# Optimization experiments

Measured on AMD Instinct MI355X. Metric: run time of the kernel, lower is better.

The kernel has to match this reference:

```python
import math
import jax, jax.numpy as jnp
from jax import lax
import numpy as np

D_MODEL = 2048
BATCH = 16
SEQ = 256
DEPTH = 4
DEC_BATCH = 4
DEC_SEQ = 1024
PAST_LEN = 512

GRID_W = 64
N_MIXERS = 4
N_LAYERS_A = (DEPTH + N_MIXERS - 1) // N_MIXERS
N_LAYERS_B = (DEPTH + N_MIXERS - 2) // N_MIXERS
N_LAYERS_C = (DEPTH + N_MIXERS - 3) // N_MIXERS
N_LAYERS_D = (DEPTH + N_MIXERS - 4) // N_MIXERS
D_FF = 4 * D_MODEL
N_MOD = 6
RMS_EPS = 1e-6
ROPE_THETA = 10000.0
Q_BLOCK = 128

A_HEADS = 16
A_HALF_DIM = D_MODEL // A_HEADS // 2
A_V_DIM = 2 * A_HALF_DIM

B_HEADS = 8
B_DK = D_MODEL // 2 // B_HEADS
B_DV = D_MODEL // B_HEADS
B_CHUNK = 64
B_IN = 2 * B_HEADS * B_DK + 2 * B_HEADS * B_DV + 4 * B_HEADS

C_HEADS = 16
C_HEAD_DIM = D_MODEL // C_HEADS
NA_ROWS_MAX = 8
NA_COLS = 16
NA_QCOLS = 16
NA_KCOLS = 32

D_HEADS = 32
D_KV_HEADS = 8
D_GROUP = D_HEADS // D_KV_HEADS
D_HEAD_DIM = D_MODEL // D_HEADS
WINDOW = 128


def rmsnorm(x, g):
    xf = x.astype(jnp.float32)
    y = xf * lax.rsqrt(jnp.mean(xf * xf, axis=-1, keepdims=True) + RMS_EPS)
    return (y * g.astype(jnp.float32)).astype(x.dtype)


def adaln_in(x, g, shift, scale):
    return rmsnorm(x, g) * (1.0 + scale) + shift


def modulation(cvec, w, b):
    m = (jax.nn.silu(cvec) @ w + b)[:, None, :]
    return jnp.split(m, N_MOD, axis=-1)


def sqrelu_mlp(h, w1, w2):
    return jnp.square(jax.nn.relu(h @ w1)) @ w2


def rope_half(x, pos):
    half = x.shape[-1] // 2
    inv = ROPE_THETA ** (-jnp.arange(half, dtype=jnp.float32) / half)
    ang = pos.astype(jnp.float32)[:, None] * inv
    ang = ang.reshape((pos.shape[0],) + (1,) * (x.ndim - 3) + (half,))
    cos, sin = jnp.cos(ang).astype(x.dtype), jnp.sin(ang).astype(x.dtype)
    x1, x2 = x[..., :half], x[..., half:]
    return jnp.concatenate([x1 * cos - x2 * sin, x1 * sin + x2 * cos], axis=-1)


def axial_rope(x):
    t = jnp.arange(x.shape[1])
    d = x.shape[-1] // 2
    return jnp.concatenate([rope_half(x[..., :d], t // GRID_W), rope_half(x[..., d:], t % GRID_W)], axis=-1)


def map_query_blocks(fn, q):
    B, T = q.shape[:2]
    nb = T // Q_BLOCK
    qb = jnp.swapaxes(q.reshape((B, nb, Q_BLOCK) + q.shape[2:]), 0, 1)
    out = lax.map(fn, (qb, jnp.arange(nb)))
    return jnp.swapaxes(out, 0, 1).reshape((B, T) + out.shape[3:])


def softmax_attn_block(qb, k, v):
    s = jnp.einsum('bqhd,bkhd->bhqk', qb, k, preferred_element_type=jnp.float32) * (qb.shape[-1] ** -0.5)
    p = jax.nn.softmax(s, axis=-1)
    return jnp.einsum('bhqk,bkhd->bqhd', p.astype(v.dtype), v)


def diff_split(h, w_in):
    B, T, _ = h.shape
    q, k, v = jnp.split(h @ w_in, 3, axis=-1)
    return (q.reshape(B, T, A_HEADS, 2, A_HALF_DIM), k.reshape(B, T, A_HEADS, 2, A_HALF_DIM),
            v.reshape(B, T, A_HEADS, A_V_DIM))


def diff_lambda(lam_p, lam_init):
    lp = lam_p.astype(jnp.float32)
    return jnp.exp(jnp.sum(lp[0] * lp[1], -1)) - jnp.exp(jnp.sum(lp[2] * lp[3], -1)) + lam_init


def diff_core(qb, k, v, lam):
    s = jnp.einsum('bqhjd,bkhjd->bhjqk', qb, k, preferred_element_type=jnp.float32) * (A_HALF_DIM ** -0.5)
    p = jax.nn.softmax(s, axis=-1)
    a = p[:, :, 0] - lam[None, :, None, None] * p[:, :, 1]
    return jnp.einsum('bhqk,bkhd->bqhd', a.astype(v.dtype), v)


def diff_out(o, subln, lam_init, w_out):
    B, T = o.shape[:2]
    return (rmsnorm(o, subln) * (1.0 - lam_init)).reshape(B, T, -1) @ w_out


def diff_attn_context(h, w_in, w_out, lam_p, subln, lam_init):
    B, T, _ = h.shape
    q, k, v = diff_split(h, w_in)
    lam = diff_lambda(lam_p, lam_init)
    o = map_query_blocks(lambda a: diff_core(a[0], k, v, lam), q)
    return diff_out(o, subln, lam_init, w_out), k.reshape(B, T, A_HEADS, A_V_DIM), v


def diff_attn_latent(h, ck, cv, w_in, w_out, lam_p, subln, lam_init):
    B, T, _ = h.shape
    q, k, v = diff_split(h, w_in)
    q, k = axial_rope(q), axial_rope(k)
    kk = jnp.concatenate([ck.reshape(B, ck.shape[1], A_HEADS, 2, A_HALF_DIM).astype(k.dtype), k], axis=1)
    vv = jnp.concatenate([cv.astype(v.dtype), v], axis=1)
    lam = diff_lambda(lam_p, lam_init)
    o = map_query_blocks(lambda a: diff_core(a[0], kk, vv, lam), q)
    return diff_out(o, subln, lam_init, w_out)


def mlstm_chunked(q, k, v, ig, lf, C0, n0, m0):
    B, T = q.shape[:2]
    L = B_CHUNK
    nc = T // L

    def to_chunks(a):
        return jnp.swapaxes(a.reshape((B, nc, L) + a.shape[2:]), 0, 1)

    xs = (to_chunks(q), to_chunks(k), to_chunks(v), to_chunks(ig), to_chunks(lf))
    causal = jnp.tril(jnp.ones((L, L), dtype=bool))

    def step(carry, xc):
        C, n, m = carry
        qc, kc, vc, ic, fc = xc
        b = jnp.cumsum(fc, axis=1)
        dm = b[:, :, None, :] - b[:, None, :, :] + ic[:, None, :, :]
        dm = jnp.where(causal[None, :, :, None], dm, -jnp.inf)
        inter = b + m[:, None, :]
        m_t = jnp.maximum(inter, jnp.max(dm, axis=2))
        w = jnp.exp(dm - m_t[:, :, None, :])
        a_in = jnp.exp(inter - m_t)
        sw = jnp.einsum('bthd,bshd->btsh', qc, kc, preferred_element_type=jnp.float32) * w
        num = (jnp.einsum('btsh,bshv->bthv', sw, vc, preferred_element_type=jnp.float32)
               + a_in[..., None] * jnp.einsum('bhvd,bthd->bthv', C, qc, preferred_element_type=jnp.float32))
        den = jnp.sum(sw, axis=2) + a_in * jnp.einsum('bhd,bthd->bth', n, qc, preferred_element_type=jnp.float32)
        h = num / jnp.maximum(jnp.abs(den), jnp.exp(-m_t))[..., None]
        wl, al = w[:, -1], a_in[:, -1]
        C_new = al[..., None, None] * C + jnp.einsum('bsh,bshv,bshd->bhvd', wl, vc, kc, preferred_element_type=jnp.float32)
        n_new = al[..., None] * n + jnp.einsum('bsh,bshd->bhd', wl, kc, preferred_element_type=jnp.float32)
        return (C_new, n_new, m_t[:, -1]), h

    init = (C0.astype(jnp.float32), n0.astype(jnp.float32), m0.astype(jnp.float32))
    (C, n, m), hs = lax.scan(step, init, xs)
    hs = jnp.swapaxes(hs, 0, 1).reshape(B, T, B_HEADS, B_DV)
    return hs, C, n, m


def mlstm_proj(h, w_in, gate_bias):
    B, T, _ = h.shape
    qk, vd = B_HEADS * B_DK, B_HEADS * B_DV
    q, k, v, o, g = jnp.split(h @ w_in, [qk, 2 * qk, 2 * qk + vd, 2 * qk + 2 * vd], axis=-1)
    q = q.reshape(B, T, B_HEADS, B_DK) * (B_DK ** -0.5)
    k = k.reshape(B, T, B_HEADS, B_DK)
    v = v.reshape(B, T, B_HEADS, B_DV)
    g = g.astype(jnp.float32).reshape(B, T, 4, B_HEADS) + gate_bias.astype(jnp.float32)
    return q, k, v, o, g


def _rev(a, d):
    return a if d == 0 else jnp.flip(a, axis=1)


def mlstm_bidir(q, k, v, g, C0, n0, m0):
    hsum, Cs, ns, ms = 0.0, [], [], []
    for d in range(2):
        ig = g[:, :, 2 * d]
        lf = jax.nn.log_sigmoid(g[:, :, 2 * d + 1])
        hd, Cd, nd, md = mlstm_chunked(_rev(q, d), _rev(k, d), _rev(v, d), _rev(ig, d), _rev(lf, d),
                                       C0[:, d], n0[:, d], m0[:, d])
        hsum = hsum + _rev(hd, d)
        Cs.append(Cd); ns.append(nd); ms.append(md)
    return hsum, jnp.stack(Cs, axis=1), jnp.stack(ns, axis=1), jnp.stack(ms, axis=1)


def mlstm_out(hsum, o, norm_w, w_out):
    B, T = hsum.shape[:2]
    hn = rmsnorm(hsum.astype(o.dtype), norm_w.reshape(B_HEADS, B_DV))
    return (hn.reshape(B, T, -1) * jax.nn.sigmoid(o)) @ w_out


def mlstm_context(h, w_in, gate_bias, norm_w, w_out):
    B = h.shape[0]
    q, k, v, o, g = mlstm_proj(h, w_in, gate_bias)
    C0 = jnp.zeros((B, 2, B_HEADS, B_DV, B_DK), jnp.float32)
    n0 = jnp.zeros((B, 2, B_HEADS, B_DK), jnp.float32)
    m0 = jnp.zeros((B, 2, B_HEADS), jnp.float32)
    hsum, C, n, m = mlstm_bidir(q, k, v, g, C0, n0, m0)
    return mlstm_out(hsum, o, norm_w, w_out), C, n, m


def mlstm_latent(h, C0, n0, m0, w_in, gate_bias, norm_w, w_out):
    q, k, v, o, g = mlstm_proj(h, w_in, gate_bias)
    hsum, _, _, _ = mlstm_bidir(q, k, v, g, C0, n0, m0)
    return mlstm_out(hsum, o, norm_w, w_out)


def na_split(h, w_in):
    B, T, _ = h.shape
    q, k, v = jnp.split(h @ w_in, 3, axis=-1)
    return tuple(a.reshape(B, T, C_HEADS, C_HEAD_DIM) for a in (q, k, v))


def na_context(h, w_in, w_out):
    B, T, _ = h.shape
    q, k, v = na_split(h, w_in)
    o = map_query_blocks(lambda a: softmax_attn_block(a[0], k, v), q)
    return o.reshape(B, T, -1) @ w_out, k, v


def na_latent(h, ck, cv, w_in, w_out, rpb):
    B, T, _ = h.shape
    rows = T // GRID_W
    kh = min(NA_ROWS_MAX, rows)
    q, k, v = na_split(h, w_in)
    ck, cv = ck.astype(k.dtype), cv.astype(v.dtype)
    qg = q.reshape(B, rows, GRID_W, C_HEADS, C_HEAD_DIM)
# ... rest of the reference not shown
```

## Files before the change

kernel.hip:

```cpp
#include <hip/hip_runtime.h>
#include <cstdio>
#include <cstdint>
#include <cmath>
namespace pg8 {
#define PG8_LAS __attribute__((address_space(3)))
typedef unsigned short bf16_t;
typedef short bf16x8 __attribute__((ext_vector_type(8)));
typedef float f32x4 __attribute__((ext_vector_type(4)));
typedef unsigned u32x4 __attribute__((ext_vector_type(4)));
constexpr int BM = 256, BK = 64, HALF = 128, HTB = HALF * BK * 2  , STAGE_BYTES = 8 * HTB, NXCD = 8, WGM = 8;

__host__ __device__ __forceinline__ int lds_byte(int r, int c) { const int st = (r >> 4) * 2 + (c >> 5), rr = r & 15, cc = c & 31, ob = rr * 64 + cc * 2; return st * 1024 + (ob ^ (((ob >> 9) & 1) << 5)); }
__host__ __device__ __forceinline__ void stage_rc(int b, int& R, int& C) { const int st = b / 1024, sb = b % 1024, swz = sb ^ (((sb >> 9) & 1) << 5); R = (st >> 1) * 16 + swz / 64; C = (st & 1) * 32 + (swz % 64) / 2; }
__host__ __device__ __forceinline__ int perm32(int rho) { const int n = rho >> 4, i = rho & 15; return 8 * (i >> 2) + 4 * n + (i & 3); }

struct Unit { int pm, pn; };
struct Gemm { const bf16_t* A; const bf16_t* Bt; int M, N, K; };

struct StaticOrder {
    int nM, nN, nwg, G, c;
    __host__ __device__ void init(int M, int N, int G_, int c_) { nM = M / BM; nN = N / BM; nwg = nM * nN; G = G_; c = c_; }
    __host__ __device__ bool next(int i, Unit& u) const {
        const long L = (long)i * G + c; if (L >= nwg) return false;
        int wgid = (int)L; { const int q = nwg / NXCD, r = nwg % NXCD, xcd = wgid % NXCD, off = wgid / NXCD; wgid = (xcd < r ? xcd * (q + 1) : r * (q + 1) + (xcd - r) * q) + off; }
// ... 285 lines not shown
    unsigned sum, cnt, mine, sp = 0u;
    for (;;) {
        sum = 0u; cnt = 0u; mine = 0u;
#pragma unroll
        for (unsigned j = 0; j < 16; ++j) { const unsigned c = xb_ld(&bar[XB_XCNT(j)]); sum += c; cnt += (c > 0u) ? 1u : 0u; mine = (j == x) ? c : mine; }
        if (sum == G) break;
        __builtin_amdgcn_s_sleep(1);
        if ((++sp & 255u) == 0u) { if (xb_ld(&bar[XB_TMO])) break; if (sp > XB_SPIN_CAP) { atomicAdd(&bar[XB_TMO], 1u); break; } }
    }
    nloc = mine > 0u ? mine : 1u; nx = cnt > 0u ? cnt : 1u;
}
__device__ __forceinline__ void xcd_barrier(const XcdBarrier& b) {
    asm volatile("s_waitcnt vmcnt(0)" ::: "memory");
    __syncthreads();
    if (threadIdx.x == 0) {
        unsigned* bar = b.bar;
        __builtin_amdgcn_s_waitcnt(0);
        unsigned nloc = b.st[0], nx = b.st[1];
        if (nloc == 0u) { xcd_barrier_complete(bar, b.x, nloc, nx); b.st[0] = nloc; b.st[1] = nx; }
        const unsigned old = xb_add(&bar[XB_XSUB(b.x)], 1u);
        const unsigned gen = old / nloc;
        if (old + 1u == (gen + 1u) * nloc) {
            __builtin_amdgcn_fence(__ATOMIC_RELEASE, "agent");
            asm volatile("s_waitcnt vmcnt(0)" ::: "memory");
            const unsigned og = xb_add(&bar[XB_TOP], 1u);
            const unsigned tg = og / nx;
            if (og + 1u == (tg + 1u) * nx) xb_add(&bar[XB_TOPGEN], 1u);
            else XB_SPIN(xb_ld(&bar[XB_TOPGEN]) == tg, bar);
            __builtin_amdgcn_fence(__ATOMIC_ACQUIRE, "agent");
            xb_add(&bar[XB_XGEN(b.x)], 1u);
            asm volatile("s_waitcnt vmcnt(0)" ::: "memory");
        } else {
            XB_SPIN(xb_ld(&bar[XB_XGEN(b.x)]) == gen, bar);
            __builtin_amdgcn_fence(__ATOMIC_ACQUIRE, "agent");
            asm volatile("s_waitcnt vmcnt(0)" ::: "memory");
        }
    }
    __syncthreads();
}

struct Args { const float* in[32]; float* out; unsigned char* ws; int ph_lo, ph_hi; };

DI void transpose_item(const float* W, int K, int N, int ld, bf16* WT, LAS float* scr, int item, int lane) {
    const int nblk = N / 32, kb = item / nblk, nb = item % nblk, k0 = 64 * kb, n0 = 32 * nb;
    float v[32];
#pragma unroll
    for (int i = 0; i < 32; ++i) { const int kk = 2 * i + (lane >> 5); v[i] = W[(size_t)(k0 + kk) * ld + n0 + (lane & 31)]; }
#pragma unroll
    for (int i = 0; i < 32; ++i) { const int kk = 2 * i + (lane >> 5); scr[kk * 33 + (lane & 31)] = v[i]; }
    asm volatile("s_waitcnt lgkmcnt(0)" ::: "memory");
    const int c = lane & 7;
#pragma unroll
    for (int j = 0; j < 4; ++j) { const int n = (lane >> 3) + 8 * j; const LAS float* s = scr + (8 * c) * 33 + n;
        u32x4 o; o.x = pk2(s[0 * 33], s[1 * 33]); o.y = pk2(s[2 * 33], s[3 * 33]); o.z = pk2(s[4 * 33], s[5 * 33]); o.w = pk2(s[6 * 33], s[7 * 33]);
        *(u32x4*)(WT + (size_t)(n0 + n) * K + k0 + 8 * c) = o; }
    asm volatile("s_waitcnt lgkmcnt(0)" ::: "memory");
}
DI void cvt_flat(const float* src, bf16* dst, size_t n8, size_t gtid, size_t nthr) {
    for (size_t i = gtid; i < n8; i += nthr) { const f32x4 a = *(const f32x4*)(src + i * 8), b = *(const f32x4*)(src + i * 8 + 4);
        u32x4 o; o.x = pk2(a[0], a[1]); o.y = pk2(a[2], a[3]); o.z = pk2(b[0], b[1]); o.w = pk2(b[2], b[3]); *(u32x4*)(dst + i * 8) = o; }
}
DI float silu(float x) { return x / (1.f + __expf(-x)); }

DI void p0a_prologue(const Args& A, ldsp lds, int G, int bid, int tid) {
    const int lane = tid & 63, wave = tid >> 6;
    unsigned char* ws = A.ws;
    const int gw = bid * NWAVES + wave, NGW = G * NWAVES;
    LAS float* scr = (LAS float*)(lds + wave * 16384);
    constexpr int I_IN = (DM / 64) * (6144 / 32), I_OUT = (DM / 64) * (DM / 32), I_DIN = (DM / 64) * (3072 / 32), I_F1 = (DM / 64) * (DFF / 32), I_F2 = (DFF / 64) * (DM / 32);
    constexpr int NITEMS = 3 * I_IN + 4 * I_OUT + I_DIN + 4 * I_F1 + 4 * I_F2;
    for (int it = gw; it < NITEMS; it += NGW) {
        int r = it;
        if (r < I_IN) { transpose_item(A.in[18], DM, 6144, 6144, (bf16*)(ws + W_AIN), scr, r, lane); continue; } r -= I_IN;
        if (r < I_OUT) { transpose_item(A.in[19], DM, DM, DM, (bf16*)(ws + W_AOUT), scr, r, lane); continue; } r -= I_OUT;
        if (r < I_IN) { transpose_item(A.in[22], DM, 6144, 6176, (bf16*)(ws + W_BIN), scr, r, lane); continue; } r -= I_IN;
        if (r < I_OUT) { transpose_item(A.in[24], DM, DM, DM, (bf16*)(ws + W_BOUT), scr, r, lane); continue; } r -= I_OUT;
        if (r < I_IN) { transpose_item(A.in[26], DM, 6144, 6144, (bf16*)(ws + W_CIN), scr, r, lane); continue; } r -= I_IN;
        if (r < I_OUT) { transpose_item(A.in[27], DM, DM, DM, (bf16*)(ws + W_COUT), scr, r, lane); continue; } r -= I_OUT;
        if (r < I_DIN) { transpose_item(A.in[29], DM, 3072, 3072, (bf16*)(ws + W_DIN), scr, r, lane); continue; } r -= I_DIN;
        if (r < I_OUT) { transpose_item(A.in[30], DM, DM, DM, (bf16*)(ws + W_DOUT), scr, r, lane); continue; } r -= I_OUT;
        if (r < 4 * I_F1) { const int L = r / I_F1; r -= L * I_F1;
            transpose_item(A.in[16] + (size_t)L * DM * DFF, DM, DFF, DFF, (bf16*)(ws + W_FF1) + (size_t)L * DM * DFF, scr, r, lane); continue; } r -= 4 * I_F1;
        { const int L = r / I_F2; r -= L * I_F2;
            transpose_item(A.in[17] + (size_t)L * DM * DFF, DFF, DM, DM, (bf16*)(ws + W_FF2) + (size_t)L * DM * DFF, scr, r, lane); }
    }
    const size_t gtid = (size_t)bid * NTHR + tid, nthr = (size_t)G * NTHR;
    cvt_flat(A.in[2], (bf16*)(ws + WS_CAK), (size_t)4 * 512 * 2048 / 8, gtid, nthr);
    cvt_flat(A.in[3], (bf16*)(ws + WS_CAV), (size_t)4 * 512 * 2048 / 8, gtid, nthr);
    cvt_flat(A.in[7], (bf16*)(ws + WS_CCK), (size_t)4 * 512 * 2048 / 8, gtid, nthr);
    cvt_flat(A.in[8], (bf16*)(ws + WS_CCV), (size_t)4 * 512 * 2048 / 8, gtid, nthr);
    cvt_flat(A.in[9], (bf16*)(ws + WS_CDK), (size_t)4 * 512 * 512 / 8, gtid, nthr);
    cvt_flat(A.in[10], (bf16*)(ws + WS_CDV), (size_t)4 * 512 * 512 / 8, gtid, nthr);
    cvt_flat(A.in[4], (bf16*)(ws + WS_SC), (size_t)4 * 2 * 8 * 256 * 128 / 8, gtid, nthr);
    if (gtid < 1024) {
        const int pos = (int)gtid >> 4, i = (int)gtid & 15;
        double inv = 1.0; for (int k = 0; k < i; ++k) inv *= 0.5623413251903491;
        const double rev = (double)pos * inv * 0.15915494309189535;
        const double fr = rev - floor(rev);
        float* rt = (float*)(ws + WS_ROPE);
        rt[gtid * 2] = __builtin_amdgcn_cosf((float)fr); rt[gtid * 2 + 1] = __builtin_amdgcn_sinf((float)fr);
    }
    float* modp = (float*)(ws + WS_MODP);
    for (int un = gw; un < 4 * 48 * 8; un += NGW) {
        const int L = un / 384, rem = un % 384, cb = rem >> 3, ks = rem & 7;
        const float* wm = A.in[13] + ((size_t)L * DM + ks * 256) * NMODC + cb * 256 + lane * 4;
        f32x4 acc[5];
#pragma unroll
        for (int c = 0; c < 5; ++c) acc[c] = (f32x4){0.f, 0.f, 0.f, 0.f};
#pragma unroll 8
        for (int k = 0; k < 256; ++k) {
            const f32x4 w = *(const f32x4*)(wm + (size_t)k * NMODC);
            const int kk = ks * 256 + k;
            const float s0 = silu(A.in[12][kk]);
            acc[0] += w * s0;
#pragma unroll
            for (int c = 1; c < 5; ++c) { const float s = silu(A.in[11][(c - 1) * DM + kk]); acc[c] += w * s; }
        }
#pragma unroll
        for (int c = 0; c < 5; ++c) *(f32x4*)(modp + ((size_t)(L * 8 + ks) * 5 + c) * NMODC + cb * 256 + lane * 4) = acc[c];
    }
}
DI void p0b_modreduce(const Args& A, int G, int bid, int tid) {
    const float* modp = (const float*)(A.ws + WS_MODP); float* mod = (float*)(A.ws + WS_MOD);
    for (int i = bid * NTHR + tid; i < 4 * 5 * NMODC; i += G * NTHR) {
        const int L = i / (5 * NMODC), rem = i % (5 * NMODC), c = rem / NMODC, col = rem % NMODC;
        float s = A.in[14][L * NMODC + col];
#pragma unroll
        for (int ks = 0; ks < 8; ++ks) s += modp[((size_t)(L * 8 + ks) * 5 + c) * NMODC + col];
        mod[i] = s;
    }
}

struct RowP {
    const bf16* Y;
    int mod_gate;
    int Lg;
    int gpost;
    int has_next;
    int Ln;
    int gpre;
    int mod_shift;
    int do_gates;
    int dry;
};
DI void row_load(const Args& A, const RowP& P, int r, int lane, f32x4 (&x)[8], u32x2 (&yw)[8]) {
    const float* src = P.Y == nullptr ? (r < NCTX ? A.in[0] + (size_t)r * DM : A.in[1] + (size_t)(r - NCTX) * DM) : A.out + (size_t)r * DM;
#pragma unroll
    for (int j = 0; j < 8; ++j) x[j] = *(const f32x4*)(src + 4 * lane + 256 * j);
    if (P.Y != nullptr) {
#pragma unroll
        for (int j = 0; j < 8; ++j) yw[j] = *(const u32x2*)(P.Y + (size_t)r * DM + 4 * lane + 256 * j);
    }
}
DI void row_proc(const Args& A, const RowP& P, ldsp lds, int r, int lane, int wave, f32x4 (&x)[8], const u32x2 (&yw)[8]) {
    bf16* H = (bf16*)(A.ws + WS_H);
    float* Xw = P.dry ? (float*)(A.ws + WS_U) : A.out; bf16* Hw = P.dry ? (bf16*)(A.ws + WS_U + 64 * MiB) : H;
    const float* mod = (const float*)(A.ws + WS_MOD); const float* gn = A.in[15];
    const int cond = r < NCTX ? 0 : 1 + ((r - NCTX) >> 10);
    if (P.Y != nullptr) {
        f32x4 y[8]; float ss = 0.f;
#pragma unroll
        for (int j = 0; j < 8; ++j) { y[j] = (f32x4){bflo(yw[j].x), bfhi(yw[j].x), bflo(yw[j].y), bfhi(yw[j].y)}; ss += (y[j][0] * y[j][0] + y[j][1] * y[j][1]) + (y[j][2] * y[j][2] + y[j][3] * y[j][3]); }
        const float rs = 1.0f / sqrtf(wave_sum(ss) * (1.f / DM) + RMS_EPS);
        const float* gate = mod + ((size_t)(P.Lg * 5 + cond) * 6 + P.mod_gate) * DM; const float* gp = gn + (size_t)P.gpost * DM;
#pragma unroll
        for (int j = 0; j < 8; ++j) { const f32x4 gt = *(const f32x4*)(gate + 4 * lane + 256 * j), gg = *(const f32x4*)(gp + 4 * lane + 256 * j);
            x[j] = x[j] + gt * (y[j] * rs * gg); }
    }
#pragma unroll
    for (int j = 0; j < 8; ++j) *(f32x4*)(Xw + (size_t)r * DM + 4 * lane + 256 * j) = x[j];
    if (P.has_next) {
        float ss = 0.f;
#pragma unroll
        for (int j = 0; j < 8; ++j) ss += (x[j][0] * x[j][0] + x[j][1] * x[j][1]) + (x[j][2] * x[j][2] + x[j][3] * x[j][3]);
        const float rs = 1.0f / sqrtf(wave_sum(ss) * (1.f / DM) + RMS_EPS);
        const float* sh = mod + ((size_t)(P.Ln * 5 + cond) * 6 + P.mod_shift) * DM; const float* sc = sh + DM; const float* gp = gn + (size_t)P.gpre * DM;
#pragma unroll
        for (int j = 0; j < 8; ++j) { const f32x4 gg = *(const f32x4*)(gp + 4 * lane + 256 * j), s1 = *(const f32x4*)(sc + 4 * lane + 256 * j), s0 = *(const f32x4*)(sh + 4 * lane + 256 * j);
            x[j] = (x[j] * rs * gg) * (1.0f + s1) + s0;
            u32x2 o; o.x = pk2(x[j][0], x[j][1]); o.y = pk2(x[j][2], x[j][3]);
            *(u32x2*)(Hw + (size_t)r * DM + 4 * lane + 256 * j) = o; }
            if (P.do_gates && !P.dry) {
                LAS float* hrow = (LAS float*)(lds + wave * 8192);
#pragma unroll
                for (int j = 0; j < 8; ++j) *(LAS f32x4*)(hrow + 4 * lane + 256 * j) = x[j];
                asm volatile("s_waitcnt lgkmcnt(0)" ::: "memory");
                const float* Wg = A.in[22] + 6144;
                float acc[32];
#pragma unroll
                for (int g = 0; g < 32; ++g) acc[g] = 0.f;
#pragma unroll 2
                for (int i = 0; i < 32; ++i) { const int c = lane + 64 * i; const float hv = hrow[c]; const float* wr = Wg + (size_t)c * 6176;
#pragma unroll
                    for (int q = 0; q < 8; ++q) { const f32x4 w = *(const f32x4*)(wr + 4 * q);
                        acc[4 * q] += hv * w[0]; acc[4 * q + 1] += hv * w[1]; acc[4 * q + 2] += hv * w[2]; acc[4 * q + 3] += hv * w[3]; } }
                float mine = 0.f;
#pragma unroll
                for (int g = 0; g < 32; ++g) { const float sg = wave_sum(acc[g]); mine = (lane == g) ? sg : mine; }
                if (lane < 32) ((float*)(A.ws + WS_GATES))[(size_t)r * 32 + lane] = mine + A.in[23][lane];
                asm volatile("s_waitcnt lgkmcnt(0)" ::: "memory");
            }
    }
}
DI void row_phase(const Args& A, const RowP& P, ldsp lds, int G, int bid, int tid) {
    const int lane = tid & 63, wave = tid >> 6;
    const int gw = bid * NWAVES + wave, NGW = G * NWAVES;
    for (int r = gw; r < NTOK; r += 2 * NGW) {
        f32x4 xa[8], xb[8]; u32x2 ya[8], yb[8];
        const int r2 = r + NGW;
        row_load(A, P, r, lane, xa, ya);
        if (r2 < NTOK) row_load(A, P, r2, lane, xb, yb);
        row_proc(A, P, lds, r, lane, wave, xa, ya);
        if (r2 < NTOK) row_proc(A, P, lds, r2, lane, wave, xb, yb);
    }
}

typedef short v4i16_t __attribute__((ext_vector_type(4)));
DI s16x4 tr_read(ldsp p) { return __builtin_bit_cast(s16x4, __builtin_amdgcn_ds_read_tr16_b64_v4i16((LAS v4i16_t*)p)); }
template <int OFF> DI s16x4 tr_asm(unsigned addr) { s16x4 r; asm volatile("ds_read_b64_tr_b16 %0, %1 offset:%2" : "=&v"(r) : "v"(addr), "i"(OFF) : "memory"); return r; }
#define MFMA32(a, b, c) __builtin_amdgcn_mfma_f32_32x32x16_bf16((a), (b), (c), 0, 0, 0)

template <int NS> DI void qk_tile(f32x16& s, ldsp kaddr, const bf16x8 (&qr)[NS]) {
#pragma unroll
    for (int i = 0; i < 16; ++i) s[i] = 0.f;
#pragma unroll
    for (int d0 = 0; d0 < NS; ++d0) { const bf16x8 a = *(const LAS bf16x8*)(kaddr + 32 * d0); s = MFMA32(a, qr[d0], s); }
}
template <int NS> DI void qk_tile_lq(f32x16& s, ldsp kaddr, ldsp qaddr) {
#pragma unroll
    for (int i = 0; i < 16; ++i) s[i] = 0.f;
#pragma unroll
    for (int d0 = 0; d0 < NS; ++d0) { const bf16x8 a = *(const LAS bf16x8*)(kaddr + 32 * d0); const bf16x8 b = *(const LAS bf16x8*)(qaddr + 32 * d0); s = MFMA32(a, b, s); }
}
template <int S> DI bf16x8 pack8(const f32x16& p) {
    u32x4 w; w.x = pk2(p[8 * S + 0], p[8 * S + 1]); w.y = pk2(p[8 * S + 2], p[8 * S + 3]); w.z = pk2(p[8 * S + 4], p[8 * S + 5]); w.w = pk2(p[8 * S + 6], p[8 * S + 7]);
    return __builtin_bit_cast(bf16x8, w);
}
template <int ND> DI void pv_tile(f32x16 (&o)[ND], ldsp vaddr, int pvb, bf16x8 p0, bf16x8 p1) {
#pragma unroll
    for (int d0 = 0; d0 < ND; ++d0) {
        const s16x4 l0 = tr_read(vaddr + 64 * d0), h0 = tr_read(vaddr + 8 * pvb + 64 * d0);
        const s16x4 l1 = tr_read(vaddr + 16 * pvb + 64 * d0), h1 = tr_read(vaddr + 24 * pvb + 64 * d0);
        const bf16x8 a0 = {l0[0], l0[1], l0[2], l0[3], h0[0], h0[1], h0[2], h0[3]};
        const bf16x8 a1 = {l1[0], l1[1], l1[2], l1[3], h1[0], h1[1], h1[2], h1[3]};
        o[d0] = MFMA32(a0, p0, o[d0]);
        o[d0] = MFMA32(a1, p1, o[d0]);
    }
}
template <int NC> DI void stage_ld(bf16x8 (&r)[NC / 64], const bf16* src, size_t gs, int tid) {
#pragma unroll
    for (int i = 0; i < NC / 64; ++i) { const int idx = tid + NTHR * i, row = idx / (NC / 8), c8 = idx % (NC / 8); r[i] = *(const bf16x8*)(src + (size_t)row * gs + c8 * 8); }
}
template <int NC> DI void stage_st(const bf16x8 (&r)[NC / 64], ldsp dst, int pb, int tid) {
#pragma unroll
    for (int i = 0; i < NC / 64; ++i) { const int idx = tid + NTHR * i, row = idx / (NC / 8), c8 = idx % (NC / 8); *(LAS bf16x8*)(dst + row * pb + c8 * 16) = r[i]; }
}

template <int RB> DI int fK(int row) { return RB == 128 ? ((row >> 1) & 7) : (row & 15); }
template <int RB> DI int fV(int row) { return RB == 128 ? (((row >> 1) & 1) << 2) : ((row & 3) << 2); }
template <int RB, bool ISV> DI void dma_tile(ldsp dst, const bf16* src, size_t gs, int wave, int lane) {
    constexpr int NI = 64 * RB / 1024 / 8, SPR = RB / 16, RPP = 1024 / RB;
    const int pos = wave * 64 + lane, row = pos / SPR, sl = pos % SPR, g = sl ^ (ISV ? fV<RB>(row) : fK<RB>(row));
    const bf16* lp = src + (size_t)row * gs + g * 8;
#pragma unroll
    for (int i = 0; i < NI; ++i)
        __builtin_amdgcn_global_load_lds((const unsigned*)(lp + (size_t)(8 * i * RPP) * gs), (LAS unsigned*)(dst + (wave + 8 * i) * 1024), 16, 0, 0);
}
#define VM_WAIT_N(n) asm volatile("s_waitcnt vmcnt(" #n ")" ::: "memory")
template <int PIECES> DI void wait_chunks(int rem) {
    if (rem >= 2) { if constexpr (PIECES == 2) VM_WAIT_N(4); else if constexpr (PIECES == 4) VM_WAIT_N(8); else VM_WAIT_N(12); }
    else if (rem == 1) { if constexpr (PIECES == 2) VM_WAIT_N(2); else if constexpr (PIECES == 4) VM_WAIT_N(4); else VM_WAIT_N(6); }
    else VM_WAIT_N(0);
}

template <int DQK, int KW, int DV, class Pol>
DI void attn_loop(ldsp lds, const Pol& P, const bf16x8 (&qr)[DQK / 16], f32x16 (&o)[DV / 32], float& m, float& l, int tid) {
    constexpr int RBK = KW * 2, RBV = DV * 2, KBYTES = 64 * RBK, VBYTES = 64 * RBV, BUF = KBYTES + VBYTES, NS = 4, PD = 3;
    constexpr int PIECES = (KBYTES + VBYTES) / 8192;
    const int lane = tid & 63, wave = __builtin_amdgcn_readfirstlane(tid >> 6), r32 = lane & 31, h2 = lane >> 5, i16 = lane & 15, tq = i16 >> 2, tp = i16 & 3, blk = (lane >> 4) & 1;
    const int kx = fK<RBK>(r32), kg0 = P.kcol / 8 + h2;
    const int krow = r32 * RBK;
    const int vbase = (4 * h2 + tq) * RBV + 32 * blk + 8 * tp;
    const int vx = RBV == 128 ? (tq >> 1) : tq;
    const int n = P.nchunks;
    asm volatile("s_waitcnt vmcnt(0) lgkmcnt(0)" ::: "memory");
#pragma unroll
    for (int k = 0; k < PD; ++k) if (k < n) { const bf16 *kp, *vp; size_t st; P.src(k, kp, vp, st); ldsp sb = lds + k * BUF; dma_tile<RBK, false>(sb, kp, st, wave, lane); dma_tile<RBV, true>(sb + KBYTES, vp, st, wave, lane); }
    for (int c = 0; c < n; ++c) {
        wait_chunks<PIECES>(n - 1 - c < PD - 1 ? n - 1 - c : PD - 1);
        __builtin_amdgcn_s_barrier(); asm volatile("" ::: "memory");
        if (c + PD < n) { const bf16 *kp, *vp; size_t st; P.src(c + PD, kp, vp, st); ldsp sb = lds + ((c + PD) & (NS - 1)) * BUF; dma_tile<RBK, false>(sb, kp, st, wave, lane); dma_tile<RBV, true>(sb + KBYTES, vp, st, wave, lane); }
        ldsp kb = lds + (c & (NS - 1)) * BUF; ldsp vb = kb + KBYTES;
        if (P.active(c)) {
#pragma unroll
            for (int kt = 0; kt < 2; ++kt) {
                f32x16 s0;
#pragma unroll
                for (int i = 0; i < 16; ++i) s0[i] = 0.f;
#pragma unroll
                for (int d0 = 0; d0 < DQK / 16; ++d0) { const bf16x8 a = *(const LAS bf16x8*)(kb + 32 * kt * RBK + krow + (((kg0 + 2 * d0) ^ kx) << 4)); s0 = MFMA32(a, qr[d0], s0); }
                P.fix(c, kt, s0);
                float mx = s0[0];
#pragma unroll
                for (int r = 1; r < 16; ++r) mx = fmaxf(mx, s0[r]);
                mx = hmax(mx) * P.sc2;
                if (!__all(mx - m <= 8.0f)) {
                    const float mn = fmaxf(m, mx), alpha = ex2(m - mn); m = mn; l *= alpha;
#pragma unroll
                    for (int d0 = 0; d0 < DV / 32; ++d0)
#pragma unroll
                        for (int r = 0; r < 16; ++r) o[d0][r] *= alpha;
                }
                float ps = 0.f;
#pragma unroll
                for (int r = 0; r < 16; ++r) { s0[r] = ex2(fmaf(s0[r], P.sc2, -m)); ps += s0[r]; }
                l += hsum(ps);
                const bf16x8 p0 = pack8<0>(s0), p1 = pack8<1>(s0);
                const unsigned va0 = (unsigned)(__UINTPTR_TYPE__)vb + (unsigned)((32 * kt) * RBV + vbase);
#pragma unroll
                for (int dp = 0; dp < DV / 64; ++dp) {
                    const unsigned a = va0 + 64 * ((2 * dp) ^ vx), b = va0 + 64 * ((2 * dp + 1) ^ vx);
                    const s16x4 l0 = tr_asm<0>(a), h0 = tr_asm<8 * RBV>(a), l1 = tr_asm<16 * RBV>(a), h1 = tr_asm<24 * RBV>(a);
                    const s16x4 m0 = tr_asm<0>(b), n0 = tr_asm<8 * RBV>(b), m1 = tr_asm<16 * RBV>(b), n1 = tr_asm<24 * RBV>(b);
                    asm volatile("s_waitcnt lgkmcnt(0)" ::: "memory"); __builtin_amdgcn_sched_barrier(0);
                    const bf16x8 a0 = {l0[0], l0[1], l0[2], l0[3], h0[0], h0[1], h0[2], h0[3]};
                    const bf16x8 a1 = {l1[0], l1[1], l1[2], l1[3], h1[0], h1[1], h1[2], h1[3]};
                    const bf16x8 b0 = {m0[0], m0[1], m0[2], m0[3], n0[0], n0[1], n0[2], n0[3]};
                    const bf16x8 b1 = {m1[0], m1[1], m1[2], m1[3], n1[0], n1[1], n1[2], n1[3]};
                    o[2 * dp] = MFMA32(a0, p0, o[2 * dp]);
                    o[2 * dp + 1] = MFMA32(b0, p0, o[2 * dp + 1]);
                    o[2 * dp] = MFMA32(a1, p1, o[2 * dp]);
                    o[2 * dp + 1] = MFMA32(b1, p1, o[2 * dp + 1]);
                }
            }
        }
    }
    asm volatile("s_waitcnt lgkmcnt(0)" ::: "memory"); __builtin_amdgcn_s_barrier(); asm volatile("" ::: "memory");
}
template <int ND> DI void store_ot(const f32x16 (&o)[ND], float inv, bf16* orow, int h2) {
#pragma unroll
    for (int d0 = 0; d0 < ND; ++d0)
#pragma unroll
        for (int g = 0; g < 4; ++g) { u32x2 w; w.x = pk2(o[d0][4 * g] * inv, o[d0][4 * g + 1] * inv); w.y = pk2(o[d0][4 * g + 2] * inv, o[d0][4 * g + 3] * inv);
            *(u32x2*)(orow + 32 * d0 + 8 * g + 4 * h2) = w; }
}

struct PolA {
    static constexpr float sc2 = 0.125f * LOG2E;
    int nchunks, kcol; const bf16* QKV; const bf16* CK; const bf16* CV; int b, h, latent;
    DI void src(int c, const bf16*& kp, const bf16*& vp, size_t& st) const {
        if (latent && c < 8) { const size_t off = ((size_t)(b * 512 + 64 * c) * 16 + h) * 128; kp = CK + off; vp = CV + off; st = 2048; }
        else { const int row = latent ? NCTX + b * 1024 + 64 * (c - 8) : b * 256 + 64 * c; kp = QKV + (size_t)row * 6144 + 2048 + h * 128; vp = kp + 2048; st = 6144; }
    }
    DI bool active(int) const { return true; }
    DI void fix(int, int, f32x16&) const {}
};
DI void phaseA(const Args& A, ldsp lds, int G, int bid, int tid) {
    const int lane = tid & 63, wave = tid >> 6, r32 = lane & 31, h2 = lane >> 5, j = wave >> 2, wq = wave & 3;
    const bf16* QKV = (const bf16*)(A.ws + WS_QKV); bf16* O = (bf16*)(A.ws + WS_O);
    const float lam_init = 0.2f;
    LAS float* xb = (LAS float*)lds;
    for (int u = bid; u < 1024; u += G) {
        PolA P; P.QKV = QKV; P.CK = (const bf16*)(A.ws + WS_CAK); P.CV = (const bf16*)(A.ws + WS_CAV); P.kcol = 64 * j;
        int rowbase;
        if (u < 512) { const int uu = (G == 256) ? ((((u >> 8) * 128 + (bid & 7) * 16 + (bid >> 4)) << 1) | ((bid >> 3) & 1)) : u;
            P.latent = 0; P.b = uu >> 5; P.h = (uu >> 1) & 15; P.nchunks = 4; rowbase = P.b * 256 + (uu & 1) * 128; }
        else { const int v0 = u - 512; const int v = (G == 256) ? ((((v0 >> 8) * 32 + (bid & 7) * 4 + (bid >> 6)) << 3) | ((bid >> 3) & 7)) : v0;
            P.latent = 1; P.b = v >> 7; P.h = (v >> 3) & 15; P.nchunks = 24; rowbase = NCTX + P.b * 1024 + (v & 7) * 128; }
        const int row = rowbase + 32 * wq + r32;
        bf16x8 qr[4];
#pragma unroll
        for (int d0 = 0; d0 < 4; ++d0) qr[d0] = *(const bf16x8*)(QKV + (size_t)row * 6144 + P.h * 128 + j * 64 + 16 * d0 + 8 * h2);
        f32x16 o[4];
#pragma unroll
        for (int d0 = 0; d0 < 4; ++d0)
#pragma unroll
            for (int r = 0; r < 16; ++r) o[d0][r] = 0.f;
        float m = -1e30f, l = 0.f;
        asm volatile("s_waitcnt vmcnt(0)" ::: "memory");
#pragma unroll
        for (int d0 = 0; d0 < 4; ++d0) asm volatile("" : "+v"(qr[d0]));
        asm volatile("" : "+v"(m));
        attn_loop<64, 128, 128, PolA>(lds, P, qr, o, m, l, tid);
        const float inv = 1.0f / l;
        if (j == 1) {
#pragma unroll
            for (int d0 = 0; d0 < 4; ++d0)
#pragma unroll
                for (int r = 0; r < 16; ++r) xb[((wq * 4 + d0) * 16 + r) * 64 + lane] = o[d0][r] * inv;
        }
        __syncthreads();
        if (j == 0) {
            const float* lp = A.in[20];
            const float d1 = wave_sum(lp[(0 * 16 + P.h) * 64 + lane] * lp[(1 * 16 + P.h) * 64 + lane]);
            const float d2 = wave_sum(lp[(2 * 16 + P.h) * 64 + lane] * lp[(3 * 16 + P.h) * 64 + lane]);
            const float lam = __expf(d1) - __expf(d2) + lam_init;
            float ss = 0.f;
#pragma unroll
            for (int d0 = 0; d0 < 4; ++d0)
#pragma unroll
                for (int r = 0; r < 16; ++r) { const float v = o[d0][r] * inv - lam * xb[((wq * 4 + d0) * 16 + r) * 64 + lane]; o[d0][r] = v; ss += v * v; }
            ss = hsum(ss);
            const float rs = (1.0f / sqrtf(ss * (1.f / 128.f) + RMS_EPS)) * (1.0f - lam_init);
            const float* sub = A.in[21];
#pragma unroll
            for (int d0 = 0; d0 < 4; ++d0)
#pragma unroll
                for (int r = 0; r < 16; ++r) o[d0][r] *= sub[32 * d0 + crow(r, h2)];
            store_ot<4>(o, rs, O + (size_t)row * DM + P.h * 128, h2);
        }
        __syncthreads();
    }
}

struct PolC {
    static constexpr float sc2 = 0.08838834764831845f * LOG2E;
    int nchunks, kcol; const bf16* QKV; const bf16* CK; const bf16* CV; int b, h, latent;
    int nb, krlo, r, r0, qc, cstart; const LAS float* rpb;
    DI void src(int c, const bf16*& kp, const bf16*& vp, size_t& st) const {
        if (latent && c >= nb) { const size_t off = ((size_t)(b * 512 + 64 * (c - nb)) * 16 + h) * 128; kp = CK + off; vp = CV + off; st = 2048; }
        else { const int row = latent ? NCTX + b * 1024 + 64 * (krlo + c) : b * 256 + 64 * c; kp = QKV + (size_t)row * 6144 + 2048 + h * 128; vp = kp + 2048; st = 6144; }
    }
    DI bool active(int c) const { return !latent || c >= nb || (krlo + c >= r0 && krlo + c < r0 + 8); }
    DI void fix(int c, int kt, f32x16& s) const {
        if (latent && c < nb) {
            int h2 = (threadIdx.x >> 5) & 1; asm volatile("" : "+v"(h2));
            const int kr = krlo + c;
            int drow = kr - r + 7; drow = drow < 0 ? 0 : (drow > 14 ? 14 : drow);
#pragma unroll
            for (int rr = 0; rr < 16; ++rr) { const int kc = 32 * kt + crow(rr, h2); const bool ok = (kc >= cstart) && (kc < cstart + 16);
                int dc = kc - qc + 15; dc = dc < 0 ? 0 : (dc > 30 ? 30 : dc);
                const float bias = rpb[drow * 31 + dc];
                s[rr] = ok ? s[rr] + bias : -INFINITY; }
        }
    }
};
DI void phaseC(const Args& A, ldsp lds, int G, int bid, int tid) {
    const int lane = tid & 63, wave = __builtin_amdgcn_readfirstlane(tid >> 6), r32 = lane & 31, h2 = lane >> 5;
    const bf16* QKV = (const bf16*)(A.ws + WS_QKV); bf16* O = (bf16*)(A.ws + WS_O);
    LAS float* rpbL = (LAS float*)(lds + 4 * 32768);
    for (int u = bid; u < 512; u += G) {
        PolC P; P.QKV = QKV; P.CK = (const bf16*)(A.ws + WS_CCK); P.CV = (const bf16*)(A.ws + WS_CCV); P.kcol = 0; P.rpb = rpbL;
        int row;
        if (u < 256) { P.latent = 0; P.b = u >> 4; P.h = u & 15; P.nchunks = 4; row = P.b * 256 + 32 * wave + r32; P.nb = 0; P.krlo = 0; P.r = 0; P.r0 = 0; P.qc = 0; P.cstart = 0; }
        else { const int v0 = u - 256; const int v = (G == 256) ? ((((bid & 7) * 8 + (bid >> 5)) << 2) | ((bid >> 3) & 3)) : v0;
            P.latent = 1; P.b = v >> 6; P.h = (v >> 2) & 15; const int R4 = v & 3;
            const int rlo = 4 * R4, rhi = 4 * R4 + 3;
            const int r0lo = rlo - 4 < 0 ? 0 : (rlo - 4 > 8 ? 8 : rlo - 4), r0hi = rhi - 4 < 0 ? 0 : (rhi - 4 > 8 ? 8 : rhi - 4);
            P.krlo = r0lo; P.nb = r0hi + 8 - r0lo; P.nchunks = P.nb + 8;
            P.r = rlo + (wave >> 1); P.r0 = P.r - 4 < 0 ? 0 : (P.r - 4 > 8 ? 8 : P.r - 4);
            P.qc = 32 * (wave & 1) + r32; P.cstart = P.qc - 8 < 0 ? 0 : (P.qc - 8 > 48 ? 48 : P.qc - 8);
            row = NCTX + P.b * 1024 + P.r * 64 + P.qc;
            for (int i = tid; i < 15 * 31; i += NTHR) rpbL[i] = A.in[28][(size_t)P.h * 465 + i] * 11.313708498984761f;
        }
        bf16x8 qr[8];
#pragma unroll
        for (int d0 = 0; d0 < 8; ++d0) qr[d0] = *(const bf16x8*)(QKV + (size_t)row * 6144 + P.h * 128 + 16 * d0 + 8 * h2);
        f32x16 o[4];
#pragma unroll
        for (int d0 = 0; d0 < 4; ++d0)
#pragma unroll
            for (int r = 0; r < 16; ++r) o[d0][r] = 0.f;
        float m = -1e30f, l = 0.f;
        asm volatile("s_waitcnt vmcnt(0)" ::: "memory");
#pragma unroll
        for (int d0 = 0; d0 < 8; ++d0) asm volatile("" : "+v"(qr[d0]));
        asm volatile("" : "+v"(m));
        attn_loop<128, 128, 128, PolC>(lds, P, qr, o, m, l, tid);
        store_ot<4>(o, 1.0f / l, O + (size_t)row * DM + P.h * 128, h2);
    }
}

struct PolD {
    static constexpr float sc2 = 0.125f * LOG2E;
    int nchunks, kcol; const bf16* QKV; const bf16* CK; const bf16* CV; int b, kvh, latent;
    int nl, kc0, qpos;
    DI void src(int c, const bf16*& kp, const bf16*& vp, size_t& st) const {
        if (latent && c >= nl) { const size_t off = ((size_t)(b * 512 + 64 * (c - nl)) * 8 + kvh) * 64; kp = CK + off; vp = CV + off; st = 512; }
        else { const int row = latent ? NCTX + b * 1024 + 64 * (kc0 + c) : b * 256 + 64 * c; kp = QKV + (size_t)row * 3072 + 2048 + kvh * 64; vp = kp + 512; st = 3072; }
    }
    DI bool active(int) const { return true; }
    DI void fix(int c, int kt, f32x16& s) const {
        if (latent && c < nl) {
            int h2 = (threadIdx.x >> 5) & 1; asm volatile("" : "+v"(h2));
#pragma unroll
            for (int rr = 0; rr < 16; ++rr) { const int kpos = 64 * (kc0 + c) + 32 * kt + crow(rr, h2); const int d = qpos - kpos;
                s[rr] = (d <= 128 && d >= -128) ? s[rr] : -INFINITY; }
        }
    }
};
DI void phaseD(const Args& A, ldsp lds, int G, int bid, int tid) {
    const int lane = tid & 63, wave = tid >> 6, r32 = lane & 31, h2 = lane >> 5, g = wave >> 1, qsub = wave & 1;
    const bf16* QKV = (const bf16*)(A.ws + WS_QKV); bf16* O = (bf16*)(A.ws + WS_O);
    for (int u = bid; u < 1024; u += G) {
        PolD P; P.QKV = QKV; P.CK = (const bf16*)(A.ws + WS_CDK); P.CV = (const bf16*)(A.ws + WS_CDV); P.kcol = 0;
        int row;
        if (u < 512) { const int uu = (G == 256) ? ((((u >> 8) * 64 + (bid & 7) * 8 + (bid >> 5)) << 2) | ((bid >> 3) & 3)) : u;
            P.latent = 0; P.b = uu >> 5; P.kvh = (uu >> 2) & 7; P.nchunks = 4; P.nl = 0; P.kc0 = 0; P.qpos = 0; row = P.b * 256 + 64 * (uu & 3) + 32 * qsub + r32; }
        else { const int v0 = u - 512; const int v = (G == 256) ? ((((v0 >> 8) * 16 + (bid & 7) * 2 + (bid >> 7)) << 4) | ((bid >> 3) & 15)) : v0;
            P.latent = 1; P.b = v >> 7; P.kvh = (v >> 4) & 7; const int qb = v & 15;
            P.kc0 = qb - 2 < 0 ? 0 : qb - 2; const int kc1 = qb + 3 > 15 ? 15 : qb + 3; P.nl = kc1 - P.kc0 + 1; P.nchunks = P.nl + 8;
            P.qpos = 64 * qb + 32 * qsub + r32; row = NCTX + P.b * 1024 + P.qpos; }
        bf16x8 qr[4];
#pragma unroll
        for (int d0 = 0; d0 < 4; ++d0) qr[d0] = *(const bf16x8*)(QKV + (size_t)row * 3072 + P.kvh * 256 + g * 64 + 16 * d0 + 8 * h2);
        f32x16 o[2];
#pragma unroll
        for (int d0 = 0; d0 < 2; ++d0)
#pragma unroll
            for (int r = 0; r < 16; ++r) o[d0][r] = 0.f;
        float m = A.in[31][P.kvh * 4 + g] * LOG2E, l = 1.0f;
        asm volatile("s_waitcnt vmcnt(0)" ::: "memory");
#pragma unroll
        for (int d0 = 0; d0 < 4; ++d0) asm volatile("" : "+v"(qr[d0]));
        asm volatile("" : "+v"(m));
        attn_loop<64, 64, 64, PolD>(lds, P, qr, o, m, l, tid);
        store_ot<2>(o, 1.0f / l, O + (size_t)row * DM + P.kvh * 256 + g * 64, h2);
    }
}

DI float logsigmoid(float x) { return fminf(x, 0.f) - log1pf(expf(-fabsf(x))); }
DI void mlstm_scan(const float* gates, int rowbase, int h, int dir, float m0, int T, LAS float* At, LAS float* Mt, LAS float* Gt, int lane) {
    float cG = 0.f, cM = m0;
#pragma unroll 1
    for (int seg = 0; seg < T; seg += 256) {
        float gi[4], gf[4];
#pragma unroll
        for (int e = 0; e < 4; ++e) { const int p = seg + lane * 4 + e, t = dir ? T - 1 - p : p; const float* gr = gates + (size_t)(rowbase + t) * 32 + dir * 16 + h;
            gi[e] = gr[0]; gf[e] = logsigmoid(gr[8]); }
        float run = 0.f;
#pragma unroll
        for (int e = 0; e < 4; ++e) { run += gf[e]; gf[e] = run; }
        float pre = run;
#pragma unroll
        for (int o = 1; o < 64; o <<= 1) { const float v = __shfl_up(pre, o); if (lane >= o) pre += v; }
        const float tot = __shfl(pre, 63);
        pre = pre - run + cG;
        float mx = -INFINITY;
#pragma unroll
        for (int e = 0; e < 4; ++e) { gf[e] += pre; gi[e] -= gf[e]; mx = fmaxf(mx, gi[e]); }
        float pm = mx;
#pragma unroll
        for (int o = 1; o < 64; o <<= 1) { const float v = __shfl_up(pm, o); if (lane >= o) pm = fmaxf(pm, v); }
        const float allm = __shfl(pm, 63);
        float ex = __shfl_up(pm, 1); if (lane == 0) ex = -INFINITY;
        float rm = fmaxf(cM, ex);
#pragma unroll
        for (int e = 0; e < 4; ++e) { const int p = seg + lane * 4 + e, t = dir ? T - 1 - p : p; rm = fmaxf(rm, gi[e]); At[t] = gi[e]; Mt[t] = rm; Gt[t] = gf[e]; }
        cG += tot; cM = fmaxf(cM, allm);
    }
}

constexpr int B_PKB = 272, B_PVB = 576, B_KBYTES = 64 * B_PKB, B_VBYTES = 64 * B_PVB, B_BUF = B_KBYTES + B_VBYTES;
constexpr int BR_K = 16384, BR_V = 32768, BR_STG = BR_K + BR_V, BR_NS = 3;
constexpr int BL_ET = BR_NS * BR_STG;
constexpr int BL_RC = BL_ET + 8192;
constexpr int BL_AD = BL_RC + 128;
constexpr int BL_MG = BL_AD + 512;
constexpr int BL_SX = BL_MG + 1024;
static_assert(BL_SX + 2048 <= LDS_PHASE_BYTES, "phase B LDS map");

template <int EL> DI void mlstm_scan8(const float* gates, int rowbase, int h, int T, int qb, float m0, ldsp lds, int wave, int lane) {
    const int dir = wave >> 2, sg = wave & 3, SL = 64 * EL;
    LAS float* Et = (LAS float*)(lds + BL_ET) + dir * 1024; LAS float* Rc = (LAS float*)(lds + BL_RC) + dir * 16; LAS float* Ad = (LAS float*)(lds + BL_AD) + dir * 64;
// ... 388 lines not shown
```

Baseline: 4.138 ms.

## Stage mLSTM gate weights in LDS and share them across rows in a block

The per-row gate projection (2048x32 fp32 weights read from global memory by every wave for every row) is moved after the row loop. Each block now stages half of the gate weight slice into LDS at a time, and each wave recomputes the normalized row from the written output plus the stored RMS scale. A multi-value shuffle reduction (reduce32) replaces 32 separate wave sums. The new path only runs when each wave handles at most four rows. It adds block barriers, a reread of x, and a dead `rep` wrapper in the attention phase.

```diff
diff --git a/kernel.hip b/kernel.hip
--- a/kernel.hip
+++ b/kernel.hip
@@ -461,7 +461,7 @@
         for (int j = 0; j < 8; ++j) yw[j] = *(const u32x2*)(P.Y + (size_t)r * DM + 4 * lane + 256 * j);
     }
 }
-DI void row_proc(const Args& A, const RowP& P, ldsp lds, int r, int lane, int wave, f32x4 (&x)[8], const u32x2 (&yw)[8]) {
+DI void row_proc(const Args& A, const RowP& P, ldsp lds, int r, int slot, int lane, int wave, f32x4 (&x)[8], const u32x2 (&yw)[8]) {
     bf16* H = (bf16*)(A.ws + WS_H);
     float* Xw = P.dry ? (float*)(A.ws + WS_U) : A.out; bf16* Hw = P.dry ? (bf16*)(A.ws + WS_U + 64 * MiB) : H;
     const float* mod = (const float*)(A.ws + WS_MOD); const float* gn = A.in[15];
@@ -489,38 +489,73 @@
             x[j] = (x[j] * rs * gg) * (1.0f + s1) + s0;
             u32x2 o; o.x = pk2(x[j][0], x[j][1]); o.y = pk2(x[j][2], x[j][3]);
             *(u32x2*)(Hw + (size_t)r * DM + 4 * lane + 256 * j) = o; }
-            if (P.do_gates && !P.dry) {
-                LAS float* hrow = (LAS float*)(lds + wave * 8192);
-#pragma unroll
-                for (int j = 0; j < 8; ++j) *(LAS f32x4*)(hrow + 4 * lane + 256 * j) = x[j];
-                asm volatile("s_waitcnt lgkmcnt(0)" ::: "memory");
-                const float* Wg = A.in[22] + 6144;
-                float acc[32];
-#pragma unroll
-                for (int g = 0; g < 32; ++g) acc[g] = 0.f;
-#pragma unroll 2
-                for (int i = 0; i < 32; ++i) { const int c = lane + 64 * i; const float hv = hrow[c]; const float* wr = Wg + (size_t)c * 6176;
-#pragma unroll
-                    for (int q = 0; q < 8; ++q) { const f32x4 w = *(const f32x4*)(wr + 4 * q);
-                        acc[4 * q] += hv * w[0]; acc[4 * q + 1] += hv * w[1]; acc[4 * q + 2] += hv * w[2]; acc[4 * q + 3] += hv * w[3]; } }
-                float mine = 0.f;
-#pragma unroll
-                for (int g = 0; g < 32; ++g) { const float sg = wave_sum(acc[g]); mine = (lane == g) ? sg : mine; }
-                if (lane < 32) ((float*)(A.ws + WS_GATES))[(size_t)r * 32 + lane] = mine + A.in[23][lane];
-                asm volatile("s_waitcnt lgkmcnt(0)" ::: "memory");
-            }
-    }
+            if (P.do_gates && !P.dry && lane == 0) ((LAS float*)(lds + 147456))[slot] = rs;
+    }
+}
+DI float reduce32(float (&a)[32], int lane) {
+#pragma unroll
+    for (int i = 0; i < 16; ++i) { const bool hi = lane & 32; const float keep = hi ? a[i + 16] : a[i], send = hi ? a[i] : a[i + 16]; a[i] = keep + __shfl_xor(send, 32); }
+#pragma unroll
+    for (int i = 0; i < 8; ++i) { const bool hi = lane & 16; const float keep = hi ? a[i + 8] : a[i], send = hi ? a[i] : a[i + 8]; a[i] = keep + __shfl_xor(send, 16); }
+#pragma unroll
+    for (int i = 0; i < 4; ++i) { const bool hi = lane & 8; const float keep = hi ? a[i + 4] : a[i], send = hi ? a[i] : a[i + 4]; a[i] = keep + __shfl_xor(send, 8); }
+#pragma unroll
+    for (int i = 0; i < 2; ++i) { const bool hi = lane & 4; const float keep = hi ? a[i + 2] : a[i], send = hi ? a[i] : a[i + 2]; a[i] = keep + __shfl_xor(send, 4); }
+    { const bool hi = lane & 2; const float keep = hi ? a[1] : a[0], send = hi ? a[0] : a[1]; a[0] = keep + __shfl_xor(send, 2); }
+    return a[0] + __shfl_xor(a[0], 1);
 }
 DI void row_phase(const Args& A, const RowP& P, ldsp lds, int G, int bid, int tid) {
     const int lane = tid & 63, wave = tid >> 6;
     const int gw = bid * NWAVES + wave, NGW = G * NWAVES;
-    for (int r = gw; r < NTOK; r += 2 * NGW) {
+    int k = 0;
+    for (int r = gw; r < NTOK; r += 2 * NGW, k += 2) {
         f32x4 xa[8], xb[8]; u32x2 ya[8], yb[8];
         const int r2 = r + NGW;
         row_load(A, P, r, lane, xa, ya);
         if (r2 < NTOK) row_load(A, P, r2, lane, xb, yb);
-        row_proc(A, P, lds, r, lane, wave, xa, ya);
-        if (r2 < NTOK) row_proc(A, P, lds, r2, lane, wave, xb, yb);
+        row_proc(A, P, lds, r, (wave * 4 + k) & 31, lane, wave, xa, ya);
+        if (r2 < NTOK) row_proc(A, P, lds, r2, (wave * 4 + k + 1) & 31, lane, wave, xb, yb);
+    }
+    if (P.do_gates && !P.dry && NTOK <= 4 * NGW) {
+        LAS float* Wl = (LAS float*)lds; LAS float* rsl = (LAS float*)(lds + 147456); LAS float* gpl = rsl + 32;
+        const float* Wg = A.in[22] + 6144; const float* mod = (const float*)(A.ws + WS_MOD); const float* gn = A.in[15];
+        asm volatile("s_waitcnt vmcnt(0)" ::: "memory");
+        __syncthreads();
+        for (int half = 0; half < 2; ++half) {
+            { f32x4 t[16];
+#pragma unroll
+              for (int i = 0; i < 16; ++i) { const int idx = tid + NTHR * i, c = idx >> 3, q = idx & 7; t[i] = *(const f32x4*)(Wg + (size_t)(half * 1024 + c) * 6176 + 4 * q); }
+#pragma unroll
+              for (int i = 0; i < 16; ++i) { const int idx = tid + NTHR * i, c = idx >> 3, q = idx & 7; *(LAS f32x4*)(Wl + c * 36 + 4 * q) = t[i]; } }
+            __syncthreads();
+            for (int kk = 0; kk < 4; ++kk) {
+                const int r = gw + kk * NGW;
+                if (r < NTOK) {
+                    const int cond = r < NCTX ? 0 : 1 + ((r - NCTX) >> 10);
+                    const float rs = rsl[wave * 4 + kk];
+                    const float* xr = A.out + (size_t)r * DM + half * 1024; const float* gpv = gn + (size_t)P.gpre * DM + half * 1024;
+                    const float* sh = mod + ((size_t)(P.Ln * 5 + cond) * 6 + P.mod_shift) * DM + half * 1024; const float* sc = sh + DM;
+                    f32x4 av[8];
+#pragma unroll
+                    for (int q = 0; q < 8; ++q) av[q] = (f32x4){0.f, 0.f, 0.f, 0.f};
+                    float hv[16];
+#pragma unroll
+                    for (int i = 0; i < 16; ++i) hv[i] = __hip_atomic_load(xr + lane + 64 * i, __ATOMIC_RELAXED, __HIP_MEMORY_SCOPE_AGENT);
+#pragma unroll
+                    for (int i = 0; i < 16; ++i) { const int c = lane + 64 * i; hv[i] = (hv[i] * rs * gpv[c]) * (1.0f + sc[c]) + sh[c]; }
+#pragma unroll
+                    for (int i = 0; i < 16; ++i) { const LAS f32x4* wrow = (const LAS f32x4*)(Wl + (lane + 64 * i) * 36);
+#pragma unroll
+                        for (int q = 0; q < 8; ++q) av[q] += wrow[q] * hv[i]; }
+                    float acc[32];
+#pragma unroll
+                    for (int q = 0; q < 8; ++q) { acc[4 * q] = av[q][0]; acc[4 * q + 1] = av[q][1]; acc[4 * q + 2] = av[q][2]; acc[4 * q + 3] = av[q][3]; }
+                    const float tot = reduce32(acc, lane); const int g = (lane >> 1) & 31;
+                    if ((lane & 1) == 0) { if (half == 0) gpl[(wave * 4 + kk) * 32 + g] = tot; else ((float*)(A.ws + WS_GATES))[(size_t)r * 32 + g] = gpl[(wave * 4 + kk) * 32 + g] + tot + A.in[23][g]; }
+                }
+            }
+            __syncthreads();
+        }
     }
 }
 
@@ -676,6 +711,7 @@
             P.latent = 0; P.b = uu >> 5; P.h = (uu >> 1) & 15; P.nchunks = 4; rowbase = P.b * 256 + (uu & 1) * 128; }
         else { const int v0 = u - 512; const int v = (G == 256) ? ((((v0 >> 8) * 32 + (bid & 7) * 4 + (bid >> 6)) << 3) | ((bid >> 3) & 7)) : v0;
             P.latent = 1; P.b = v >> 7; P.h = (v >> 3) & 15; P.nchunks = 24; rowbase = NCTX + P.b * 1024 + (v & 7) * 128; }
+        { const int rep = 1;
         const int row = rowbase + 32 * wq + r32;
         bf16x8 qr[4];
 #pragma unroll
@@ -690,7 +726,7 @@
 #pragma unroll
         for (int d0 = 0; d0 < 4; ++d0) asm volatile("" : "+v"(qr[d0]));
         asm volatile("" : "+v"(m));
-        attn_loop<64, 128, 128, PolA>(lds, P, qr, o, m, l, tid);
+        if (rep == 1) attn_loop<64, 128, 128, PolA>(lds, P, qr, o, m, l, tid);
         const float inv = 1.0f / l;
         if (j == 1) {
 #pragma unroll
@@ -719,6 +755,7 @@
             store_ot<4>(o, rs, O + (size_t)row * DM + P.h * 128, h2);
         }
         __syncthreads();
+        }
     }
 }
 
```

New measurement: 4.029 ms. 1.03x faster.
